# Kernel optimization log

Measured on AMD Instinct MI355X. Metric: run time of the kernel, lower is better.

Reference implementation:

```python
"""Hybrid streaming-encoder trunk (YOCO-style dual path).

Layers 0..N_A-1: macaron half-step SwiGLU -> Griffin recurrent block (causal depthwise conv + RG-LRU) -> macaron half-step SwiGLU.
After the last A layer one shared K/V (differential-attention keys with QK-norm + rotary, values, key-side lambda vectors) is built from the residual stream.
Layers N_A..DEPTH-1: macaron half-step SwiGLU -> differential attention (own queries, shared K/V, chunk-causal mask) -> macaron half-step SwiGLU.

Input  x: (BATCH, SEQ, D_MODEL) float32
Output  : (BATCH, SEQ, D_MODEL)
"""
import math
import jax, jax.numpy as jnp
from jax import lax

D_MODEL = 1024
BATCH = 4
SEQ = 4096
DEPTH = 4

CHUNK = 64
Q_BLOCK = 128
N_A_LAYERS = DEPTH // 2
N_B_LAYERS = DEPTH - N_A_LAYERS
D_FF = 2816
D_RNN = D_MODEL
N_LRU_BLOCKS = 8
LRU_BLOCK = D_RNN // N_LRU_BLOCKS
CONV_WIDTH = 4
LRU_C = 8.0
N_HEADS = 8
HEAD_DIM = D_MODEL // (2 * N_HEADS)
ROPE_THETA = 10000.0
EPS = 1e-6
SUBLN_EPS = 1e-5


def rmsnorm(x, g, eps=EPS):
    xf = x.astype(jnp.float32)
    y = xf * lax.rsqrt(jnp.mean(xf * xf, axis=-1, keepdims=True) + eps)
    return (y * g.astype(jnp.float32)).astype(x.dtype)


def swiglu(h, w_gate, w_up, w_down):
    return (jax.nn.silu(h @ w_gate) * (h @ w_up)) @ w_down


def causal_depthwise_conv(x, w, b):
    S = x.shape[1]
    xp = jnp.pad(x, ((0, 0), (CONV_WIDTH - 1, 0), (0, 0)))
    out = b
    for k in range(CONV_WIDTH):
        out = out + xp[:, k:k + S, :] * w[k]
    return out


def _lru_combine(c1, c2):
    a1, b1 = c1
    a2, b2 = c2
    return a1 * a2, a2 * b1 + b2


def rg_lru(x, w_a, b_a, w_x, b_x, lam):
    B, S, _ = x.shape
    xb = x.reshape(B, S, N_LRU_BLOCKS, LRU_BLOCK)
    gate_a = jnp.einsum('bsnh,nhk->bsnk', xb, w_a).reshape(B, S, D_RNN) + b_a
    gate_x = jnp.einsum('bsnh,nhk->bsnk', xb, w_x).reshape(B, S, D_RNN) + b_x
    r = jax.nn.sigmoid(gate_a.astype(jnp.float32))
    i = jax.nn.sigmoid(gate_x.astype(jnp.float32))
    log_a = -LRU_C * r * jax.nn.softplus(-lam.astype(jnp.float32))
    a = jnp.exp(log_a)
    mult = jnp.sqrt(-jnp.expm1(2.0 * log_a))
    bx = mult * (i * x.astype(jnp.float32))
    _, h = lax.associative_scan(_lru_combine, (a, bx), axis=1)
    return h.astype(x.dtype)


def recurrent_block(h, w_in, conv_w, conv_b, w_a, b_a, w_x, b_x, lam, w_out):
    proj = h @ w_in
    gate, rec = proj[..., :D_RNN], proj[..., D_RNN:]
    rec = causal_depthwise_conv(rec, conv_w, conv_b)
    rec = rg_lru(rec, w_a, b_a, w_x, b_x, lam)
    return (jax.nn.gelu(gate) * rec) @ w_out


def rope_tables(S):
    pos = jnp.arange(S, dtype=jnp.float32)
    inv_freq = ROPE_THETA ** (-jnp.arange(0, HEAD_DIM, 2, dtype=jnp.float32) / HEAD_DIM)
    ang = pos[:, None] * inv_freq[None, :]
    ang = jnp.concatenate([ang, ang], axis=-1)
    return jnp.cos(ang), jnp.sin(ang)


def apply_rope(t, cos, sin):
    tf = t.astype(jnp.float32)
    half = HEAD_DIM // 2
    rot = jnp.concatenate([-tf[..., half:], tf[..., :half]], axis=-1)
    c = cos[None, :, None, None, :]
    s = sin[None, :, None, None, :]
    return (tf * c + rot * s).astype(t.dtype)


def shared_kv(x, kv_norm, w_k, w_v, k_norm, cos, sin):
    B, S, _ = x.shape
    h = rmsnorm(x, kv_norm)
    k = (h @ w_k).reshape(B, S, N_HEADS, 2, HEAD_DIM)
    k = apply_rope(rmsnorm(k, k_norm), cos, sin)
    k = k.transpose(0, 2, 3, 1, 4)
    v = (h @ w_v).reshape(B, S, N_HEADS, 2 * HEAD_DIM).transpose(0, 2, 1, 3)
    return k, v


def diff_attention(h, k, v, w_q, q_norm, lq1, lq2, lk1, lk2, sub_norm, w_o, cos, sin, lambda_init):
    B, S, _ = h.shape
    nb = S // Q_BLOCK
    q = (h @ w_q).reshape(B, S, N_HEADS, 2, HEAD_DIM)
    q = apply_rope(rmsnorm(q, q_norm), cos, sin) * (HEAD_DIM ** -0.5)
    q_blocks = q.reshape(B, nb, Q_BLOCK, N_HEADS, 2, HEAD_DIM).transpose(1, 0, 3, 4, 2, 5)
    lam = (jnp.exp(jnp.sum((lq1 * lk1).astype(jnp.float32)))
           - jnp.exp(jnp.sum((lq2 * lk2).astype(jnp.float32))) + lambda_init)
    key_chunk = jnp.arange(S) // CHUNK
    vf = v.astype(jnp.float32)

    def one_block(args):
        qb, bi = args
        scores = jnp.einsum('bhcqd,bhckd->bhcqk', qb, k, preferred_element_type=jnp.float32)
        q_chunk = (bi * Q_BLOCK + jnp.arange(Q_BLOCK)) // CHUNK
        mask = key_chunk[None, :] <= q_chunk[:, None]
        p = jax.nn.softmax(jnp.where(mask, scores, -jnp.inf), axis=-1)
        attn = p[:, :, 0] - lam * p[:, :, 1]
        return jnp.einsum('bhqk,bhkd->bhqd', attn, vf)

    o = lax.map(one_block, (q_blocks, jnp.arange(nb)))
    o = o.transpose(1, 0, 3, 2, 4).reshape(B, S, N_HEADS, 2 * HEAD_DIM)
    o = rmsnorm(o, sub_norm, SUBLN_EPS) * (1.0 - lambda_init)
    return o.reshape(B, S, D_MODEL).astype(h.dtype) @ w_o


def setup_inputs(seed: int = 0) -> dict:
    key = jax.random.key(seed)
    ks = iter(jax.random.split(key, 64))
    f32 = jnp.float32

    def dense(shape, fan_in):
        return jax.random.normal(next(ks), shape, f32) * (fan_in ** -0.5)

    def gain(shape):
        return 1.0 + 0.02 * jax.random.normal(next(ks), shape, f32)

    def bias(shape):
        return 0.01 * jax.random.normal(next(ks), shape, f32)

    nA, nB = N_A_LAYERS, N_B_LAYERS
    u = jax.random.uniform(next(ks), (nA, D_RNN), f32, 0.9, 0.999)
    a0 = u ** (1.0 / LRU_C)
    rec_lambda = jnp.log(a0) - jnp.log1p(-a0)
    return {
        'x': jax.random.normal(next(ks), (BATCH, SEQ, D_MODEL), f32),
        'ffn1_norm': gain((DEPTH, D_MODEL)),
        'ffn1_w_gate': dense((DEPTH, D_MODEL, D_FF), D_MODEL),
        'ffn1_w_up': dense((DEPTH, D_MODEL, D_FF), D_MODEL),
        'ffn1_w_down': dense((DEPTH, D_FF, D_MODEL), D_FF),
        'ffn2_norm': gain((DEPTH, D_MODEL)),
        'ffn2_w_gate': dense((DEPTH, D_MODEL, D_FF), D_MODEL),
        'ffn2_w_up': dense((DEPTH, D_MODEL, D_FF), D_MODEL),
        'ffn2_w_down': dense((DEPTH, D_FF, D_MODEL), D_FF),
        'mix_norm': gain((DEPTH, D_MODEL)),
        'rec_w_in': dense((nA, D_MODEL, 2 * D_RNN), D_MODEL),
        'rec_conv_w': dense((nA, CONV_WIDTH, D_RNN), CONV_WIDTH),
        'rec_conv_b': bias((nA, D_RNN)),
        'rec_w_a': dense((nA, N_LRU_BLOCKS, LRU_BLOCK, LRU_BLOCK), LRU_BLOCK),
        'rec_b_a': bias((nA, D_RNN)),
        'rec_w_x': dense((nA, N_LRU_BLOCKS, LRU_BLOCK, LRU_BLOCK), LRU_BLOCK),
        'rec_b_x': bias((nA, D_RNN)),
        'rec_lambda': rec_lambda,
        'rec_w_out': dense((nA, D_RNN, D_MODEL), D_RNN),
        'kv_norm': gain((D_MODEL,)),
        'w_k': dense((D_MODEL, 2 * N_HEADS * HEAD_DIM), D_MODEL),
        'w_v': dense((D_MODEL, 2 * N_HEADS * HEAD_DIM), D_MODEL),
        'k_norm': gain((HEAD_DIM,)),
        'lambda_k1': 0.1 * jax.random.normal(next(ks), (HEAD_DIM,), f32),
        'lambda_k2': 0.1 * jax.random.normal(next(ks), (HEAD_DIM,), f32),
        'attn_w_q': dense((nB, D_MODEL, 2 * N_HEADS * HEAD_DIM), D_MODEL),
        'q_norm': gain((nB, HEAD_DIM)),
        'lambda_q1': 0.1 * jax.random.normal(next(ks), (nB, HEAD_DIM), f32),
        'lambda_q2': 0.1 * jax.random.normal(next(ks), (nB, HEAD_DIM), f32),
        'sub_norm': gain((nB, 2 * HEAD_DIM)),
        'attn_w_o': dense((nB, 2 * N_HEADS * HEAD_DIM, D_MODEL), 2 * N_HEADS * HEAD_DIM),
    }


def reference(x, ffn1_norm, ffn1_w_gate, ffn1_w_up, ffn1_w_down,
              ffn2_norm, ffn2_w_gate, ffn2_w_up, ffn2_w_down, mix_norm,
              rec_w_in, rec_conv_w, rec_conv_b, rec_w_a, rec_b_a, rec_w_x, rec_b_x,
              rec_lambda, rec_w_out, kv_norm, w_k, w_v, k_norm, lambda_k1, lambda_k2,
              attn_w_q, q_norm, lambda_q1, lambda_q2, sub_norm, attn_w_o):
    S = x.shape[1]
    cos, sin = rope_tables(S)
    k_shared, v_shared = None, None
    for layer in range(DEPTH):
        if layer == N_A_LAYERS:
            k_shared, v_shared = shared_kv(x, kv_norm, w_k, w_v, k_norm, cos, sin)
        x = x + 0.5 * swiglu(rmsnorm(x, ffn1_norm[layer]), ffn1_w_gate[layer],
                             ffn1_w_up[layer], ffn1_w_down[layer])
        h = rmsnorm(x, mix_norm[layer])
        if layer < N_A_LAYERS:
            a = layer
            x = x + recurrent_block(h, rec_w_in[a], rec_conv_w[a], rec_conv_b[a], rec_w_a[a],
                                    rec_b_a[a], rec_w_x[a], rec_b_x[a], rec_lambda[a], rec_w_out[a])
        else:
            j = layer - N_A_LAYERS
            lambda_init = 0.8 - 0.6 * math.exp(-0.3 * layer)
            x = x + diff_attention(h, k_shared, v_shared, attn_w_q[j], q_norm[j], lambda_q1[j],
                                   lambda_q2[j], lambda_k1, lambda_k2, sub_norm[j], attn_w_o[j],
                                   cos, sin, lambda_init)
        x = x + 0.5 * swiglu(rmsnorm(x, ffn2_norm[layer]), ffn2_w_gate[layer],
                             ffn2_w_up[layer], ffn2_w_down[layer])
    return x
```

## Files before the change

### kernel.hip

```cpp
#include <hip/hip_runtime.h>
#include <hip/hip_cooperative_groups.h>
#include <cstdio>
#include <cstdint>
#include <cmath>
namespace cg = cooperative_groups;
__device__ __forceinline__ float shx(float v, int k, int lane) { return __int_as_float(__builtin_amdgcn_ds_bpermute((lane ^ k) << 2, __float_as_int(v))); }
__device__ __forceinline__ float shl_from(float v, int src) { return __int_as_float(__builtin_amdgcn_ds_bpermute(src << 2, __float_as_int(v))); }
__device__ __forceinline__ unsigned lo4_enc(float x, float hif, unsigned e) { const float inv = (e >= 12u) ? __uint_as_float((265u - e) << 23) : 0.f; float q = rintf((x - hif) * inv) + 8.f; q = fminf(fmaxf(q, 0.f), 15.f); return (unsigned)q; }
__device__ __forceinline__ float lo4_dec(unsigned nib, unsigned e) { const float sc = (e >= 12u) ? __uint_as_float((e - 11u) << 23) : 0.f; return ((float)nib - 8.f) * sc; }
namespace pg8 {
#define PG8_LAS __attribute__((address_space(3)))
typedef unsigned short bf16_t;
typedef short bf16x8 __attribute__((ext_vector_type(8)));
typedef float f32x4 __attribute__((ext_vector_type(4)));
typedef unsigned u32x4 __attribute__((ext_vector_type(4)));
constexpr int BM = 256, BK = 64, HALF = 128, HTB = HALF * BK * 2  , STAGE_BYTES = 8 * HTB, NXCD = 8, WGM = 8;

__host__ __device__ __forceinline__ int lds_byte(int r, int c) { const int st = (r >> 4) * 2 + (c >> 5), rr = r & 15, cc = c & 31, ob = rr * 64 + cc * 2; return st * 1024 + (ob ^ (((ob >> 9) & 1) << 5)); }
__host__ __device__ __forceinline__ void stage_rc(int b, int& R, int& C) { const int st = b / 1024, sb = b % 1024, swz = sb ^ (((sb >> 9) & 1) << 5); R = (st >> 1) * 16 + swz / 64; C = (st & 1) * 32 + (swz % 64) / 2; }
__host__ __device__ __forceinline__ int perm32(int rho) { const int n = rho >> 4, i = rho & 15; return 8 * (i >> 2) + 4 * n + (i & 3); }

struct Unit { int pm, pn; };
struct Gemm { const bf16_t* A; const bf16_t* Bt; int M, N, K; };

// ... 519 lines not shown
        const float hstart = EA * hc + EH;
        hc = TA * hc + TH; Asp *= TA;
        if (PASS == 2) {
#pragma unroll
            for (int mt = 0; mt < 4; ++mt)
#pragma unroll
                for (int r = 0; r < 4; ++r) xl[(16 * mt + r) * 132] = hl[4 * mt + r] + Pm[4 * mt + r] * hstart;
            LDS_BARRIER();
            const f32x4 h00 = *(const LAS f32x4*)(xf + rho0 * 132 + cg8 * 8), h01 = *(const LAS f32x4*)(xf + rho0 * 132 + cg8 * 8 + 4);
            const f32x4 h10 = *(const LAS f32x4*)(xf + rho1 * 132 + cg8 * 8), h11 = *(const LAS f32x4*)(xf + rho1 * 132 + cg8 * 8 + 4);
            u32x4 y0, y1;
            y0.x = cvt_pk_bf16(bf_lo(Gc0.x) * h00[0], bf_hi(Gc0.x) * h00[1]); y0.y = cvt_pk_bf16(bf_lo(Gc0.y) * h00[2], bf_hi(Gc0.y) * h00[3]);
            y0.z = cvt_pk_bf16(bf_lo(Gc0.z) * h01[0], bf_hi(Gc0.z) * h01[1]); y0.w = cvt_pk_bf16(bf_lo(Gc0.w) * h01[2], bf_hi(Gc0.w) * h01[3]);
            y1.x = cvt_pk_bf16(bf_lo(Gc1.x) * h10[0], bf_hi(Gc1.x) * h10[1]); y1.y = cvt_pk_bf16(bf_lo(Gc1.y) * h10[2], bf_hi(Gc1.y) * h10[3]);
            y1.z = cvt_pk_bf16(bf_lo(Gc1.z) * h11[0], bf_hi(Gc1.z) * h11[1]); y1.w = cvt_pk_bf16(bf_lo(Gc1.w) * h11[2], bf_hi(Gc1.w) * h11[3]);
            *(u32x4*)(ybase + (size_t)(ci * 64) * 1024) = y0; *(u32x4*)(ybase + (size_t)(ci * 64 + 1) * 1024) = y1;
        }
    }
#undef SC_LOAD
    if (PASS == 1 && fq == 0) { spanA[(size_t)(b * 8 + sp) * 1024 + ch] = Asp; spanH[(size_t)(b * 8 + sp) * 1024 + ch] = hc; }
    __syncthreads();
}

constexpr int AT_K = 0, AT_V = 9216, AT_BUF = 27648;
__device__ __forceinline__ int crow(int r, int hi) { return (r & 3) + 8 * (r >> 2) + 4 * hi; }
__device__ __forceinline__ void attn_qk(const LAS unsigned char* buf, const bf16x8 (&qf)[4], u32x4 (&pw)[4], float& lsum, const int q, const int hi) {
    const LAS unsigned char* Kb = buf + AT_K;
    f32x16 p0, p1;
#pragma unroll
    for (int r = 0; r < 16; ++r) { p0[r] = 0.f; p1[r] = 0.f; }
    {   bf16x8 kf[4];
        const LAS unsigned char* kq = Kb + q * 144 + hi * 16;
#define AT_KREAD(i) do { kf[(i) & 3] = *(const LAS bf16x8*)(kq + ((i) & 1) * (32 * 144) + ((i) >> 1) * 32); } while (0)
        AT_KREAD(0); AT_KREAD(1); AT_KREAD(2); AT_KREAD(3);
        __builtin_amdgcn_sched_barrier(0);
#pragma unroll
        for (int i = 0; i < 8; ++i) {
            if (i & 1) p1 = __builtin_amdgcn_mfma_f32_32x32x16_bf16(kf[i & 3], qf[i >> 1], p1, 0, 0, 0); else p0 = __builtin_amdgcn_mfma_f32_32x32x16_bf16(kf[i & 3], qf[i >> 1], p0, 0, 0, 0);
            if (i + 4 < 8) AT_KREAD(i + 4);
            __builtin_amdgcn_sched_barrier(0);
        }
#undef AT_KREAD
    }
    __builtin_amdgcn_sched_barrier(0);
    float sa = 0.f, sb = 0.f;
#pragma unroll
    for (int r = 0; r < 16; ++r) { p0[r] = __builtin_amdgcn_exp2f(p0[r]); p1[r] = __builtin_amdgcn_exp2f(p1[r]); sa += p0[r]; sb += p1[r]; }
    lsum += sa + sb;
#pragma unroll
    for (int e = 0; e < 4; ++e) { pw[0][e] = cvt_pk_bf16(p0[2 * e], p0[2 * e + 1]); pw[1][e] = cvt_pk_bf16(p0[8 + 2 * e], p0[8 + 2 * e + 1]); pw[2][e] = cvt_pk_bf16(p1[2 * e], p1[2 * e + 1]); pw[3][e] = cvt_pk_bf16(p1[8 + 2 * e], p1[8 + 2 * e + 1]); }
    __builtin_amdgcn_sched_barrier(0);
}
__device__ __forceinline__ void attn_pv(const LAS unsigned char* buf, const u32x4 (&pw)[4], f32x16 (&o)[4], const int q, const int hi) {
    bf16x8 vf[4];
    const LAS unsigned char* vq = buf + AT_V + q * 144 + hi * 16;
#define AT_VREAD(i) do { vf[(i) & 3] = *(const LAS bf16x8*)(vq + ((i) >> 2) * (32 * 144) + ((i) & 3) * 32); } while (0)
    AT_VREAD(0); AT_VREAD(1); AT_VREAD(2); AT_VREAD(3);
    __builtin_amdgcn_sched_barrier(0);
#pragma unroll
    for (int i = 0; i < 16; ++i) {
        o[i >> 2] = __builtin_amdgcn_mfma_f32_32x32x16_bf16(__builtin_bit_cast(bf16x8, pw[i & 3]), vf[i & 3], o[i >> 2], 0, 0, 0);
        if (i + 4 < 16) AT_VREAD(i + 4);
        __builtin_amdgcn_sched_barrier(0);
    }
#undef AT_VREAD
}
__device__ __forceinline__ void attn_unit(CParams& P, LAS unsigned char* lds, int b, int h, int qb, int j, float lam, float osc, const int tid) {
    const int lane = tid & 63, w = __builtin_amdgcn_readfirstlane(tid >> 6), q = lane & 31, hi = lane >> 5;
    const bf16_t* Q = (const bf16_t*)(P.ws + WS_QO); bf16_t* O = (bf16_t*)(P.ws + WS_O);
    const bf16_t* Kg = (const bf16_t*)(P.ws + WS_K); const bf16_t* VT = (const bf16_t*)(P.ws + WS_VT);
    float* scr = (float*)(P.ws + WS_ASCR) + (size_t)blockIdx.x * 32768;
    const int NT = 4 * qb + 4, mylast = 4 * qb + (w >> 1);
    const int row0 = b * SEQ + qb * 256 + 32 * w;
    const int kr = tid >> 3, kc = tid & 7;
    const int dv0 = tid >> 3, dv1 = (tid + 512) >> 3;
    const int vko = 32 * (kc >> 1) + 8 * (kc & 1);
    f32x16 o[4];
    for (int c = 0; c < 2; ++c) {
        bf16x8 qf[4];
#pragma unroll
        for (int ds = 0; ds < 4; ++ds) qf[ds] = *(const bf16x8*)(Q + (size_t)(row0 + q) * 1024 + h * 128 + c * 64 + 16 * ds + 8 * hi);
#pragma unroll
        for (int d = 0; d < 4; ++d)
#pragma unroll
            for (int r = 0; r < 16; ++r) o[d][r] = 0.f;
        float lsum = 0.f;
        const bf16_t* ksrc = Kg + ((size_t)(b * SEQ + kr)) * 1024 + h * 128 + c * 64 + kc * 8;
        const bf16_t* vsrc0 = VT + ((size_t)((b * 8 + h) * 128 + dv0)) * 4096 + kc * 8;
        const bf16_t* vsrc1 = VT + ((size_t)((b * 8 + h) * 128 + dv1)) * 4096 + kc * 8;
#define AT_LOADSET(S, t) do { rk##S = *(const u32x4*)(ksrc + (size_t)(t) * 65536); rv0##S = *(const u32x4*)(vsrc0 + (t) * 64); rv1##S = *(const u32x4*)(vsrc1 + (t) * 64); } while (0)
#define AT_WRITESET(S, Bp) do { LAS unsigned char* B_ = (Bp); *(LAS u32x4*)(B_ + AT_K + kr * 144 + kc * 16) = rk##S; \
            *(LAS u32x2*)(B_ + AT_V + dv0 * 144 + vko) = (u32x2){rv0##S.x, rv0##S.y}; *(LAS u32x2*)(B_ + AT_V + dv0 * 144 + vko + 16) = (u32x2){rv0##S.z, rv0##S.w}; \
            *(LAS u32x2*)(B_ + AT_V + dv1 * 144 + vko) = (u32x2){rv1##S.x, rv1##S.y}; *(LAS u32x2*)(B_ + AT_V + dv1 * 144 + vko + 16) = (u32x2){rv1##S.z, rv1##S.w}; } while (0)
        u32x4 rkA, rv0A, rv1A, rkB, rv0B, rv1B;
        AT_LOADSET(A, 0); AT_LOADSET(B, 1);
        AT_WRITESET(A, lds);
        LDS_BARRIER();
        u32x4 pw[4];
        int b0 = 0, bm1 = 2 * AT_BUF, bp1 = AT_BUF;
#define AT_HEAD(kt, SL) { const int tn_ = ((kt) + 2 < NT) ? (kt) + 2 : NT - 1; AT_LOADSET(SL, tn_); }
#define AT_TAIL(SW) do { AT_WRITESET(SW, lds + bp1); LDS_BARRIER(); bm1 = b0; b0 = bp1; bp1 = (bp1 == 2 * AT_BUF) ? 0 : bp1 + AT_BUF; } while (0)
        if (w < 4) {
            for (int kt = 0; kt < NT; kt += 2) {
                AT_HEAD(kt, A);
                if (kt <= mylast) { attn_qk(lds + b0, qf, pw, lsum, q, hi); attn_pv(lds + b0, pw, o, q, hi); }
                AT_TAIL(B);
                AT_HEAD(kt + 1, B);
                if (kt + 1 <= mylast) { attn_qk(lds + b0, qf, pw, lsum, q, hi); attn_pv(lds + b0, pw, o, q, hi); }
                AT_TAIL(A); }
        } else {
            for (int kt = 0; kt < NT; kt += 2) {
                AT_HEAD(kt, A);
                if (kt >= 1 && kt - 1 <= mylast) attn_pv(lds + bm1, pw, o, q, hi);
                if (kt <= mylast) attn_qk(lds + b0, qf, pw, lsum, q, hi);
                AT_TAIL(B);
                AT_HEAD(kt + 1, B);
                if (kt <= mylast) attn_pv(lds + bm1, pw, o, q, hi);
                if (kt + 1 <= mylast) attn_qk(lds + b0, qf, pw, lsum, q, hi);
                AT_TAIL(A); }
            if (NT - 1 <= mylast) attn_pv(lds + bm1, pw, o, q, hi);
        }
#undef AT_HEAD
#undef AT_TAIL
#undef AT_LOADSET
#undef AT_WRITESET
        lsum += shx(lsum, 32, lane);
        LAS float* wsf = (LAS float*)(lds + 3 * AT_BUF) + w * 32;
        if (hi == 0) wsf[q] = 1.0f / lsum;
        const LAS float* wl = wsf + 4 * hi;
        float* sp = scr + (size_t)tid * 64;
        if (c == 0) {
#pragma unroll
            for (int r4 = 0; r4 < 4; ++r4) {
                f32x4 li;
#pragma unroll
                for (int e = 0; e < 4; ++e) li[e] = wl[e + 8 * r4];
#pragma unroll
                for (int d = 0; d < 4; ++d) { f32x4 v;
#pragma unroll
                    for (int e = 0; e < 4; ++e) v[e] = o[d][4 * r4 + e] * li[e];
                    *(f32x4*)(sp + d * 16 + 4 * r4) = v; }
            }
        } else {
            const float* gs = P.in[29] + j * 128;
            float gsv[4];
#pragma unroll
            for (int d = 0; d < 4; ++d) gsv[d] = gs[32 * d + q] * osc;
            bf16_t* obase2 = O + (size_t)(row0 + (lane >> 4)) * 1024 + h * 128 + (lane & 15) * 8;
            LAS unsigned char* stg = lds + 84992 + w * 4608;
#pragma unroll
            for (int r4 = 0; r4 < 4; ++r4) {
                f32x4 li, s1[4];
#pragma unroll
                for (int e = 0; e < 4; ++e) li[e] = wl[e + 8 * r4];
#pragma unroll
                for (int d = 0; d < 4; ++d) s1[d] = *(const f32x4*)(sp + d * 16 + 4 * r4);
#pragma unroll
                for (int e = 0; e < 4; ++e) {
                    float df[4]; float sq = 0.f;
#pragma unroll
                    for (int d = 0; d < 4; ++d) { df[d] = s1[d][e] - lam * (o[d][4 * r4 + e] * li[e]); sq += df[d] * df[d]; }
                    sq += shx(sq, 1, lane); sq += shx(sq, 2, lane); sq += shx(sq, 4, lane); sq += shx(sq, 8, lane); sq += shx(sq, 16, lane);
                    const float rinv = __builtin_amdgcn_rsqf(sq * (1.0f / 128.0f) + 1e-5f);
                    LAS unsigned short* sr = (LAS unsigned short*)(stg + ((e + 8 * (r4 & 1) + 4 * hi) * 288) + q * 2);
#pragma unroll
                    for (int d = 0; d < 4; ++d) sr[32 * d] = cvt_bf16(df[d] * rinv * gsv[d]);
                }
                if (r4 & 1) {
                    LDS_WAIT();
#pragma unroll
                    for (int i = 0; i < 4; ++i) {
                        const u32x4 v = *(const LAS u32x4*)(stg + ((lane >> 4) + 4 * i) * 288 + (lane & 15) * 16);
                        bf16_t* op = obase2; asm volatile("" : "+v"(op));
                        *(u32x4*)(op + (size_t)(16 * (r4 >> 1) + 4 * i) * 1024) = v; }
                    LDS_WAIT();
                }
            }
        }
        __syncthreads();
    }
}

#define XB_TMO      128
#define XB_XCNT(j)  (256  + 64 * (j))
#define XB_XSUB(j)  (1280 + 64 * (j))
#define XB_XGEN(j)  (2304 + 64 * (j))
#define XB_TOP      3328
#define XB_TOPGEN   3392
#define XCD_BAR_WORDS 3456
#define XB_SPIN_CAP (1u << 18)

__device__ __forceinline__ unsigned xb_ld(unsigned* p)              { return __hip_atomic_load(p, __ATOMIC_RELAXED, __HIP_MEMORY_SCOPE_AGENT); }
__device__ __forceinline__ unsigned xb_add(unsigned* p, unsigned v) { return __hip_atomic_fetch_add(p, v, __ATOMIC_RELAXED, __HIP_MEMORY_SCOPE_AGENT); }
__device__ __forceinline__ unsigned xb_xcc_id() { return (unsigned)__builtin_amdgcn_s_getreg((3 << 11) | 20) & 0xFu; }
#define XB_SPIN(cond, bar) do { unsigned _sp = 0; while (cond) { __builtin_amdgcn_s_sleep(1); \
    if ((++_sp & 255u) == 0u) { if (xb_ld(&(bar)[XB_TMO])) break; if (_sp > XB_SPIN_CAP) { atomicAdd(&(bar)[XB_TMO], 1u); break; } } } } while (0)

struct XcdBarrier {
    unsigned* bar; unsigned x;
    volatile LAS unsigned* st;
};

__device__ __forceinline__ XcdBarrier xcd_barrier_post(unsigned* bar, volatile LAS unsigned* st) {
// ... 27 lines not shown
        const unsigned gen = old / nloc;
        if (old + 1u == (gen + 1u) * nloc) {
            __builtin_amdgcn_fence(__ATOMIC_RELEASE, "agent");
            asm volatile("s_waitcnt vmcnt(0)" ::: "memory");
            const unsigned og = xb_add(&bar[XB_TOP], 1u);
            const unsigned tg = og / nx;
            if (og + 1u == (tg + 1u) * nx) xb_add(&bar[XB_TOPGEN], 1u);
            else XB_SPIN(xb_ld(&bar[XB_TOPGEN]) == tg, bar);
            __builtin_amdgcn_fence(__ATOMIC_ACQUIRE, "agent");
            xb_add(&bar[XB_XGEN(b.x)], 1u);
            asm volatile("s_waitcnt vmcnt(0)" ::: "memory");
        } else {
            XB_SPIN(xb_ld(&bar[XB_XGEN(b.x)]) == gen, bar);
            __builtin_amdgcn_fence(__ATOMIC_ACQUIRE, "agent");
            asm volatile("s_waitcnt vmcnt(0)" ::: "memory");
        }
    }
    __syncthreads();
}


__device__ __forceinline__ pg8::RsCache make_rs_cache(LAS unsigned char* lds, const float* ss, int N, const int tid) {
    pg8::StaticOrder S; S.init(MROWS, N, (int)gridDim.x, (int)blockIdx.x); pg8::Unit u0; u0.pm = 0; u0.pn = 0; const bool any = S.next(0, u0);
    LAS float* tab = (LAS float*)(lds + 131072 + 1024);
    if (any && tid < 256) tab[tid] = pg8::row_rs(ss, u0.pm * 256 + tid);
    __syncthreads();
    return pg8::RsCache{tab, any ? u0.pm : -1, ss};
}
template <class Epi> __device__ __forceinline__ void run_gemm(LAS unsigned char* lds, const bf16_t* A, const bf16_t* Bt, int N, int K, const Epi& E, const int tid) {
    pg8::Gemm g{A, Bt, MROWS, N, K}; pg8::StaticOrder S; S.init(MROWS, N, (int)gridDim.x, (int)blockIdx.x);
    pg8::gemm_phase<Epi, pg8::StaticOrder, true, true>(lds, g, S, E, tid);
}
enum { OP_PRO = 0, OP_UP, OP_DOWN, OP_RECIN, OP_SCAN1, OP_SCAN2, OP_RECOUT, OP_KV, OP_QG, OP_ATTN, OP_WO };
constexpr int N_STEPS = 32;

__global__ void __launch_bounds__(NTHREADS) mega_fwd(Params P0) {
    extern __shared__ __attribute__((aligned(16))) unsigned char lds_raw[];
    LAS unsigned char* lds = (LAS unsigned char*)lds_raw;
    cg::grid_group grid = cg::this_grid();
    volatile LAS unsigned* bar_st = (volatile LAS unsigned*)(lds + 131072 + 256);
    if (threadIdx.x < 2) bar_st[threadIdx.x] = 0u;
    __syncthreads();
    XcdBarrier xbar = xcd_barrier_post((unsigned*)(P0.ws + WS_BAR), bar_st);
    const int wave_s = __builtin_amdgcn_readfirstlane(threadIdx.x >> 6);
    auto mk_tid = [&]() -> int { unsigned z = 0u; asm volatile("" : "+v"(z)); return (wave_s << 6) + (int)__builtin_amdgcn_mbcnt_hi(~0u, __builtin_amdgcn_mbcnt_lo(~0u, z)); };
#define MK_TID() mk_tid()
    const int G = gridDim.x, bx = blockIdx.x, vcu = (G % 8 == 0) ? (bx % 8) * (G / 8) + bx / 8 : bx;
    for (int st = P0.ph_lo; st < P0.ph_hi; ++st) {
        int op, layer = 0, f = 0;
        if (st == 0) op = OP_PRO;
        else if (st <= 16) { const int k = (st - 1) & 7; layer = (st - 1) >> 3; f = layer * 2 + (k >= 6);
            op = (k == 0 || k == 6) ? OP_UP : (k == 1 || k == 7) ? OP_DOWN : (k == 2) ? OP_RECIN : (k == 3) ? OP_SCAN1 : (k == 4) ? OP_SCAN2 : OP_RECOUT; }
        else if (st == 17) { op = OP_KV; layer = 2; }
        else { const int q = st - 18, k = q % 7; layer = 2 + q / 7; f = layer * 2 + (k >= 5);
            op = (k == 0 || k == 5) ? OP_UP : (k == 1 || k == 6) ? OP_DOWN : (k == 2) ? OP_QG : (k == 3) ? OP_ATTN : OP_WO; }
        if (st > P0.ph_lo && st != 18) { if (P0.rep_mask & 0x4000) grid.sync(); else xcd_barrier(xbar, MK_TID() == 0); if (P0.rep_mask & 0x8000) { xcd_barrier(xbar, MK_TID() == 0); xcd_barrier(xbar, MK_TID() == 0); } }
        const int a = layer, jl = layer - 2;
#ifndef OPMASK
#define OPMASK 0xFFFF
#endif
#define HAS(o) ((OPMASK >> (o)) & 1)
#ifndef PROBE_REP_MASK
#define PROBE_REP_MASK 0
#endif
        const int nrep = ((P0.rep_mask >> op) & 1) ? 2 : 1;
        for (int rep = 0; rep < nrep; ++rep) {
        if (rep) xcd_barrier(xbar, MK_TID() == 0);
        int tid = MK_TID(); asm volatile("" : "+v"(tid));
        CParams* Pp = (CParams*)__builtin_amdgcn_kernarg_segment_ptr(); asm volatile("" : "+s"(Pp)); CParams& P = *Pp;
        unsigned char* ws = P.ws; asm volatile("" : "+s"(ws));
        bf16_t* XB = (bf16_t*)(ws + WS_XB); float* ss = (float*)(ws + WS_SS); bf16_t* HB = (bf16_t*)(ws + WS_H);
        switch (op) {
        case OP_PRO: if (HAS(0)) prologue(P, lds, vcu, G, tid); break;
        case OP_UP: if (HAS(1)) { pg8::EpiSwiglu E{HB, make_rs_cache(lds, ss, 5632, tid)}; run_gemm(lds, XB, (const bf16_t*)(ws + WS_W + (size_t)f * W_FFN_STRIDE), 5632, 1024, E, tid);
            if (f < 7 && G == 256 && rep == 0) {
                if (bx >= 128) { const int lane = tid & 63, wave = __builtin_amdgcn_readfirstlane(tid >> 6); LAS float* scr = (LAS float*)(lds + wave * 16384);
                    for (int it = (bx - 128) * NWAVES + wave; it < 4224; it += 128 * NWAVES) ffn_item(P, f + 1, it, scr, lane); }
            } else if (f < 7 && rep == 0) { const int lane = tid & 63, wave = __builtin_amdgcn_readfirstlane(tid >> 6); LAS float* scr = (LAS float*)(lds + wave * 16384);
                for (int it = vcu * NWAVES + wave; it < 4224; it += G * NWAVES) ffn_item(P, f + 1, it, scr, lane); }
        } break;
        case OP_DOWN: case OP_RECOUT: case OP_WO: if (HAS(2)) {
            const bf16_t* A = (op == OP_DOWN) ? HB : (op == OP_RECOUT) ? (const bf16_t*)(ws + WS_Y) : (const bf16_t*)(ws + WS_O);
            const bf16_t* Bt = (op == OP_DOWN) ? (const bf16_t*)(ws + WS_W + (size_t)f * W_FFN_STRIDE + W_FFN_DN) : (op == OP_RECOUT) ? (const bf16_t*)(ws + W_REC + (size_t)a * W_REC_STRIDE + W_REC_OUT) : (const bf16_t*)(ws + W_O + (size_t)jl * 2 * MiB);
            pg8::EpiResid E{(st == N_STEPS - 1) ? P.out : nullptr, XB, (unsigned char*)(ws + WS_XL), ss, (op == OP_DOWN) ? 0.5f : 1.0f}; run_gemm(lds, A, Bt, 1024, (op == OP_DOWN) ? 2816 : 1024, E, tid); } break;
        case OP_RECIN: if (HAS(3)) { pg8::EpiRecIn E{(bf16_t*)(ws + WS_GG), (bf16_t*)(ws + WS_REC), make_rs_cache(lds, ss, 2048, tid)}; run_gemm(lds, XB, (const bf16_t*)(ws + W_REC + (size_t)a * W_REC_STRIDE), 2048, 1024, E, tid); } break;
        case OP_SCAN1: if (HAS(4)) for (int u = vcu; u < 256; u += G) scan_unit<1>(P, lds, a, u >> 6, (u >> 3) & 7, u & 7, tid); break;
        case OP_SCAN2: if (HAS(5)) for (int u = vcu; u < 256; u += G) scan_unit<2>(P, lds, a, u >> 6, (u >> 3) & 7, u & 7, tid); break;
        case OP_KV: case OP_QG: if (HAS(7)) {
            const bool kv = (op == OP_KV);
            pg8::EpiQK E{kv ? (bf16_t*)(ws + WS_K) : (bf16_t*)(ws + WS_QO), (bf16_t*)(ws + WS_VT), make_rs_cache(lds, ss, kv ? 2048 : 1024, tid), kv ? P.in[22] : P.in[26] + jl * 64, (const float*)(ws + WS_COS), (const float*)(ws + WS_SIN), kv ? 1.0f : 0.125f * 1.4426950408889634f};
            run_gemm(lds, XB, kv ? (const bf16_t*)(ws + W_KV) : (const bf16_t*)(ws + W_Q + (size_t)jl * 2 * MiB), kv ? 2048 : 1024, 1024, E, tid); } break;
        case OP_ATTN: if (HAS(9)) {
            const int lane = tid & 63;
            const float q1 = P.in[27][jl * 64 + lane], q2 = P.in[28][jl * 64 + lane], k1 = P.in[23][lane], k2 = P.in[24][lane];
            const float linit = jl ? P.linit[1] : P.linit[0];
            const float lam = __uint_as_float(__builtin_amdgcn_readfirstlane(__float_as_uint(__expf(wave_sum(q1 * k1, lane)) - __expf(wave_sum(q2 * k2, lane)) + linit)));
            for (int pr = vcu; pr < 256; pr += G) { const int bh = pr >> 3, s = pr & 7;
                attn_unit(P, lds, bh >> 3, bh & 7, 15 - s, jl, lam, 1.0f - linit, tid);
                attn_unit(P, lds, bh >> 3, bh & 7, s, jl, lam, 1.0f - linit, tid); }
        } break;
        }
        }
    }
}

#ifndef MK_PER_STEP
#define MK_PER_STEP 0
#endif
extern "C" void kernel_launch(void* const* d_in, const int* in_sizes, int n_in, void* d_out, int out_size, void* d_ws, size_t ws_size, hipStream_t stream) {
    static int grid = 0;
    if (grid == 0) {
        int dev = 0, cus = 0, per_cu = 0;
        if (n_in != 31 || out_size != MROWS * DM || ws_size < WS_END) { fprintf(stderr, "kernel_launch: unexpected shapes (n_in %d out %d ws %zu)\n", n_in, out_size, ws_size); grid = -1; return; }
        hipGetDevice(&dev); hipDeviceGetAttribute(&cus, hipDeviceAttributeMultiprocessorCount, dev);
        hipFuncSetAttribute((const void*)mega_fwd, hipFuncAttributeMaxDynamicSharedMemorySize, LDS_BYTES);
        hipOccupancyMaxActiveBlocksPerMultiprocessor(&per_cu, (const void*)mega_fwd, NTHREADS, LDS_BYTES);
        (void)hipGetLastError();
        if (per_cu < 1) per_cu = 1;
        grid = cus * 1;
        if (grid <= 0) grid = 256;
    }
    if (grid < 0) return;
// ... 16 lines not shown
```

Before: 3.505 ms.

## Fuse both differential-attention maps into one K/V pass with LDS-staged queries

The attention unit now computes both softmax maps (the two 64-dim query/key halves) in a single sweep over the key tiles, loading each V tile once and sharing it between the two maps instead of running two separate passes over K/V. Queries are staged in LDS per wave instead of being held in registers. The first map's normalized output is no longer spilled to a global scratch buffer; the two accumulators are combined directly in registers. The old split-wave software pipeline is replaced by a simpler double-buffered loop where waves past their causal limit only help load tiles. This doubles accumulator register pressure and raises LDS use per block, which could reduce occupancy or cause spills.

```diff
diff --git a/kernel.hip b/kernel.hip
--- a/kernel.hip
+++ b/kernel.hip
@@ -565,163 +565,145 @@
     __syncthreads();
 }
 
-constexpr int AT_K = 0, AT_V = 9216, AT_BUF = 27648;
+constexpr int AT_K1 = 0, AT_K2 = 9216, AT_V = 18432, AT_BUF = 36864, AT_Q = 2 * AT_BUF, AT_QW = 8704;
 __device__ __forceinline__ int crow(int r, int hi) { return (r & 3) + 8 * (r >> 2) + 4 * hi; }
-__device__ __forceinline__ void attn_qk(const LAS unsigned char* buf, const bf16x8 (&qf)[4], u32x4 (&pw)[4], float& lsum, const int q, const int hi) {
-    const LAS unsigned char* Kb = buf + AT_K;
-    f32x16 p0, p1;
-#pragma unroll
-    for (int r = 0; r < 16; ++r) { p0[r] = 0.f; p1[r] = 0.f; }
-    {   bf16x8 kf[4];
-        const LAS unsigned char* kq = Kb + q * 144 + hi * 16;
-#define AT_KREAD(i) do { kf[(i) & 3] = *(const LAS bf16x8*)(kq + ((i) & 1) * (32 * 144) + ((i) >> 1) * 32); } while (0)
-        AT_KREAD(0); AT_KREAD(1); AT_KREAD(2); AT_KREAD(3);
+__device__ __forceinline__ void attn_map(const LAS unsigned char* Kb, const LAS unsigned char* Vb, const LAS unsigned char* Qc, f32x16 (&o)[4], float& lsum, const int q, const int hi) {
+    u32x4 pw[4];
+    const LAS unsigned char* kq = Kb + q * 144 + hi * 16;
+#pragma unroll
+    for (int blk = 0; blk < 2; ++blk) {
+        f32x16 p;
+#pragma unroll
+        for (int r = 0; r < 16; ++r) p[r] = 0.f;
+        bf16x8 kf[2], qf[2];
+#define AT_KQ(ds) do { kf[(ds) & 1] = *(const LAS bf16x8*)(kq + blk * (32 * 144) + (ds) * 32); qf[(ds) & 1] = *(const LAS bf16x8*)(Qc + (ds) * 32); } while (0)
+        AT_KQ(0); AT_KQ(1);
         __builtin_amdgcn_sched_barrier(0);
 #pragma unroll
-        for (int i = 0; i < 8; ++i) {
-            if (i & 1) p1 = __builtin_amdgcn_mfma_f32_32x32x16_bf16(kf[i & 3], qf[i >> 1], p1, 0, 0, 0); else p0 = __builtin_amdgcn_mfma_f32_32x32x16_bf16(kf[i & 3], qf[i >> 1], p0, 0, 0, 0);
-            if (i + 4 < 8) AT_KREAD(i + 4);
+        for (int ds = 0; ds < 4; ++ds) { p = __builtin_amdgcn_mfma_f32_32x32x16_bf16(kf[ds & 1], qf[ds & 1], p, 0, 0, 0); if (ds + 2 < 4) AT_KQ(ds + 2); __builtin_amdgcn_sched_barrier(0); }
+#undef AT_KQ
+        float sa = 0.f;
+#pragma unroll
+        for (int r = 0; r < 16; ++r) { p[r] = __builtin_amdgcn_exp2f(p[r]); sa += p[r]; }
+        lsum += sa;
+#pragma unroll
+        for (int e = 0; e < 4; ++e) { pw[2 * blk][e] = cvt_pk_bf16(p[2 * e], p[2 * e + 1]); pw[2 * blk + 1][e] = cvt_pk_bf16(p[8 + 2 * e], p[8 + 2 * e + 1]); }
+        __builtin_amdgcn_sched_barrier(0);
+    }
+    {   bf16x8 vf[3];
+        const LAS unsigned char* vq = Vb + q * 144 + hi * 16;
+#define AT_VREAD(i) do { vf[(i) % 3] = *(const LAS bf16x8*)(vq + ((i) >> 2) * (32 * 144) + ((i) & 3) * 32); } while (0)
+        AT_VREAD(0); AT_VREAD(1); AT_VREAD(2);
+        __builtin_amdgcn_sched_barrier(0);
+#pragma unroll
+        for (int i = 0; i < 16; ++i) {
+            o[i >> 2] = __builtin_amdgcn_mfma_f32_32x32x16_bf16(__builtin_bit_cast(bf16x8, pw[i & 3]), vf[i % 3], o[i >> 2], 0, 0, 0);
+            if (i + 3 < 16) AT_VREAD(i + 3);
             __builtin_amdgcn_sched_barrier(0);
         }
-#undef AT_KREAD
-    }
-    __builtin_amdgcn_sched_barrier(0);
-    float sa = 0.f, sb = 0.f;
-#pragma unroll
-    for (int r = 0; r < 16; ++r) { p0[r] = __builtin_amdgcn_exp2f(p0[r]); p1[r] = __builtin_amdgcn_exp2f(p1[r]); sa += p0[r]; sb += p1[r]; }
-    lsum += sa + sb;
-#pragma unroll
-    for (int e = 0; e < 4; ++e) { pw[0][e] = cvt_pk_bf16(p0[2 * e], p0[2 * e + 1]); pw[1][e] = cvt_pk_bf16(p0[8 + 2 * e], p0[8 + 2 * e + 1]); pw[2][e] = cvt_pk_bf16(p1[2 * e], p1[2 * e + 1]); pw[3][e] = cvt_pk_bf16(p1[8 + 2 * e], p1[8 + 2 * e + 1]); }
-    __builtin_amdgcn_sched_barrier(0);
-}
-__device__ __forceinline__ void attn_pv(const LAS unsigned char* buf, const u32x4 (&pw)[4], f32x16 (&o)[4], const int q, const int hi) {
-    bf16x8 vf[4];
-    const LAS unsigned char* vq = buf + AT_V + q * 144 + hi * 16;
-#define AT_VREAD(i) do { vf[(i) & 3] = *(const LAS bf16x8*)(vq + ((i) >> 2) * (32 * 144) + ((i) & 3) * 32); } while (0)
-    AT_VREAD(0); AT_VREAD(1); AT_VREAD(2); AT_VREAD(3);
-    __builtin_amdgcn_sched_barrier(0);
-#pragma unroll
-    for (int i = 0; i < 16; ++i) {
-        o[i >> 2] = __builtin_amdgcn_mfma_f32_32x32x16_bf16(__builtin_bit_cast(bf16x8, pw[i & 3]), vf[i & 3], o[i >> 2], 0, 0, 0);
-        if (i + 4 < 16) AT_VREAD(i + 4);
-        __builtin_amdgcn_sched_barrier(0);
-    }
 #undef AT_VREAD
-}
-__device__ __forceinline__ void attn_unit(CParams& P, LAS unsigned char* lds, int b, int h, int qb, int j, float lam, float osc, const int tid) {
+    }
+}
+__device__ __forceinline__ void attn_unit(CParams& P, LAS unsigned char* lds, int b, int h, int qb, int j, float lam, float linit, const int tid_in) {
+    int tid = tid_in; asm volatile("" : "+v"(tid));
     const int lane = tid & 63, w = __builtin_amdgcn_readfirstlane(tid >> 6), q = lane & 31, hi = lane >> 5;
     const bf16_t* Q = (const bf16_t*)(P.ws + WS_QO); bf16_t* O = (bf16_t*)(P.ws + WS_O);
     const bf16_t* Kg = (const bf16_t*)(P.ws + WS_K); const bf16_t* VT = (const bf16_t*)(P.ws + WS_VT);
-    float* scr = (float*)(P.ws + WS_ASCR) + (size_t)blockIdx.x * 32768;
     const int NT = 4 * qb + 4, mylast = 4 * qb + (w >> 1);
     const int row0 = b * SEQ + qb * 256 + 32 * w;
-    const int kr = tid >> 3, kc = tid & 7;
-    const int dv0 = tid >> 3, dv1 = (tid + 512) >> 3;
-    const int vko = 32 * (kc >> 1) + 8 * (kc & 1);
-    f32x16 o[4];
-    for (int c = 0; c < 2; ++c) {
-        bf16x8 qf[4];
-#pragma unroll
-        for (int ds = 0; ds < 4; ++ds) qf[ds] = *(const bf16x8*)(Q + (size_t)(row0 + q) * 1024 + h * 128 + c * 64 + 16 * ds + 8 * hi);
-#pragma unroll
-        for (int d = 0; d < 4; ++d)
-#pragma unroll
-            for (int r = 0; r < 16; ++r) o[d][r] = 0.f;
-        float lsum = 0.f;
-        const bf16_t* ksrc = Kg + ((size_t)(b * SEQ + kr)) * 1024 + h * 128 + c * 64 + kc * 8;
-        const bf16_t* vsrc0 = VT + ((size_t)((b * 8 + h) * 128 + dv0)) * 4096 + kc * 8;
-        const bf16_t* vsrc1 = VT + ((size_t)((b * 8 + h) * 128 + dv1)) * 4096 + kc * 8;
-#define AT_LOADSET(S, t) do { rk##S = *(const u32x4*)(ksrc + (size_t)(t) * 65536); rv0##S = *(const u32x4*)(vsrc0 + (t) * 64); rv1##S = *(const u32x4*)(vsrc1 + (t) * 64); } while (0)
-#define AT_WRITESET(S, Bp) do { LAS unsigned char* B_ = (Bp); *(LAS u32x4*)(B_ + AT_K + kr * 144 + kc * 16) = rk##S; \
-            *(LAS u32x2*)(B_ + AT_V + dv0 * 144 + vko) = (u32x2){rv0##S.x, rv0##S.y}; *(LAS u32x2*)(B_ + AT_V + dv0 * 144 + vko + 16) = (u32x2){rv0##S.z, rv0##S.w}; \
-            *(LAS u32x2*)(B_ + AT_V + dv1 * 144 + vko) = (u32x2){rv1##S.x, rv1##S.y}; *(LAS u32x2*)(B_ + AT_V + dv1 * 144 + vko + 16) = (u32x2){rv1##S.z, rv1##S.w}; } while (0)
-        u32x4 rkA, rv0A, rv1A, rkB, rv0B, rv1B;
-        AT_LOADSET(A, 0); AT_LOADSET(B, 1);
-        AT_WRITESET(A, lds);
+    LAS unsigned char* Qw = lds + AT_Q + w * AT_QW;
+    {
+        const bf16_t* qsrc = Q + (size_t)(row0 + (lane >> 4)) * 1024 + h * 128 + (lane & 15) * 8;
+        u32x4 qv[8];
+#pragma unroll
+        for (int i = 0; i < 8; ++i) qv[i] = *(const u32x4*)(qsrc + (size_t)(4 * i) * 1024);
+#pragma unroll
+        for (int i = 0; i < 8; ++i) *(LAS u32x4*)(Qw + ((lane >> 4) + 4 * i) * 272 + (lane & 15) * 16) = qv[i];
+    }
+    const LAS unsigned char* Qc0 = Qw + q * 272 + hi * 16;
+    f32x16 o1[4], o2[4];
+#pragma unroll
+    for (int d = 0; d < 4; ++d)
+#pragma unroll
+        for (int r = 0; r < 16; ++r) { o1[d][r] = 0.f; o2[d][r] = 0.f; }
+    float l1 = 0.f, l2 = 0.f;
+#define AT_ADDR() \
+    const int kr = tid >> 4, kc16 = tid & 15; \
+    const unsigned koff = (unsigned)(((b * SEQ + kr) * 1024 + h * 128 + kc16 * 8) * 2);          \
+    const int kdst = ((kc16 < 8) ? AT_K1 : AT_K2) + kr * 144 + (kc16 & 7) * 16;              \
+    const int dv0 = tid >> 3, kc = tid & 7; \
+    const unsigned voff = (unsigned)((((b * 8 + h) * 128 + dv0) * 4096 + kc * 8) * 2);           \
+    const int vdst = AT_V + dv0 * 144 + 32 * (kc >> 1) + 8 * (kc & 1);
+    u32x4 rk0, rk1, rv0, rv1;
+#define AT_LOAD(t) do { const unsigned ko_ = koff + (unsigned)(t) * 131072u, vo_ = voff + (unsigned)(t) * 128u; \
+        rk0 = *(const u32x4*)((const char*)Kg + ko_); rk1 = *(const u32x4*)((const char*)Kg + (ko_ + 65536u)); \
+        rv0 = *(const u32x4*)((const char*)VT + vo_); rv1 = *(const u32x4*)((const char*)VT + (vo_ + 524288u)); } while (0)
+#define AT_WRITE(Bp) do { LAS unsigned char* B_ = (Bp); *(LAS u32x4*)(B_ + kdst) = rk0; *(LAS u32x4*)(B_ + kdst + 32 * 144) = rk1; \
+        *(LAS u32x2*)(B_ + vdst) = (u32x2){rv0.x, rv0.y}; *(LAS u32x2*)(B_ + vdst + 16) = (u32x2){rv0.z, rv0.w}; \
+        *(LAS u32x2*)(B_ + vdst + 64 * 144) = (u32x2){rv1.x, rv1.y}; *(LAS u32x2*)(B_ + vdst + 64 * 144 + 16) = (u32x2){rv1.z, rv1.w}; } while (0)
+    {   AT_ADDR()
+        AT_LOAD(0);
+        AT_WRITE(lds);
         LDS_BARRIER();
-        u32x4 pw[4];
-        int b0 = 0, bm1 = 2 * AT_BUF, bp1 = AT_BUF;
-#define AT_HEAD(kt, SL) { const int tn_ = ((kt) + 2 < NT) ? (kt) + 2 : NT - 1; AT_LOADSET(SL, tn_); }
-#define AT_TAIL(SW) do { AT_WRITESET(SW, lds + bp1); LDS_BARRIER(); bm1 = b0; b0 = bp1; bp1 = (bp1 == 2 * AT_BUF) ? 0 : bp1 + AT_BUF; } while (0)
-        if (w < 4) {
-            for (int kt = 0; kt < NT; kt += 2) {
-                AT_HEAD(kt, A);
-                if (kt <= mylast) { attn_qk(lds + b0, qf, pw, lsum, q, hi); attn_pv(lds + b0, pw, o, q, hi); }
-                AT_TAIL(B);
-                AT_HEAD(kt + 1, B);
-                if (kt + 1 <= mylast) { attn_qk(lds + b0, qf, pw, lsum, q, hi); attn_pv(lds + b0, pw, o, q, hi); }
-                AT_TAIL(A); }
-        } else {
-            for (int kt = 0; kt < NT; kt += 2) {
-                AT_HEAD(kt, A);
-                if (kt >= 1 && kt - 1 <= mylast) attn_pv(lds + bm1, pw, o, q, hi);
-                if (kt <= mylast) attn_qk(lds + b0, qf, pw, lsum, q, hi);
-                AT_TAIL(B);
-                AT_HEAD(kt + 1, B);
-                if (kt <= mylast) attn_pv(lds + bm1, pw, o, q, hi);
-                if (kt + 1 <= mylast) attn_qk(lds + b0, qf, pw, lsum, q, hi);
-                AT_TAIL(A); }
-            if (NT - 1 <= mylast) attn_pv(lds + bm1, pw, o, q, hi);
-        }
-#undef AT_HEAD
-#undef AT_TAIL
-#undef AT_LOADSET
-#undef AT_WRITESET
-        lsum += shx(lsum, 32, lane);
-        LAS float* wsf = (LAS float*)(lds + 3 * AT_BUF) + w * 32;
-        if (hi == 0) wsf[q] = 1.0f / lsum;
-        const LAS float* wl = wsf + 4 * hi;
-        float* sp = scr + (size_t)tid * 64;
-        if (c == 0) {
-#pragma unroll
-            for (int r4 = 0; r4 < 4; ++r4) {
-                f32x4 li;
-#pragma unroll
-                for (int e = 0; e < 4; ++e) li[e] = wl[e + 8 * r4];
-#pragma unroll
-                for (int d = 0; d < 4; ++d) { f32x4 v;
-#pragma unroll
-                    for (int e = 0; e < 4; ++e) v[e] = o[d][4 * r4 + e] * li[e];
-                    *(f32x4*)(sp + d * 16 + 4 * r4) = v; }
-            }
-        } else {
-            const float* gs = P.in[29] + j * 128;
-            float gsv[4];
-#pragma unroll
-            for (int d = 0; d < 4; ++d) gsv[d] = gs[32 * d + q] * osc;
-            bf16_t* obase2 = O + (size_t)(row0 + (lane >> 4)) * 1024 + h * 128 + (lane & 15) * 8;
-            LAS unsigned char* stg = lds + 84992 + w * 4608;
-#pragma unroll
-            for (int r4 = 0; r4 < 4; ++r4) {
-                f32x4 li, s1[4];
-#pragma unroll
-                for (int e = 0; e < 4; ++e) li[e] = wl[e + 8 * r4];
-#pragma unroll
-                for (int d = 0; d < 4; ++d) s1[d] = *(const f32x4*)(sp + d * 16 + 4 * r4);
-#pragma unroll
-                for (int e = 0; e < 4; ++e) {
-                    float df[4]; float sq = 0.f;
-#pragma unroll
-                    for (int d = 0; d < 4; ++d) { df[d] = s1[d][e] - lam * (o[d][4 * r4 + e] * li[e]); sq += df[d] * df[d]; }
-                    sq += shx(sq, 1, lane); sq += shx(sq, 2, lane); sq += shx(sq, 4, lane); sq += shx(sq, 8, lane); sq += shx(sq, 16, lane);
-                    const float rinv = __builtin_amdgcn_rsqf(sq * (1.0f / 128.0f) + 1e-5f);
-                    LAS unsigned short* sr = (LAS unsigned short*)(stg + ((e + 8 * (r4 & 1) + 4 * hi) * 288) + q * 2);
-#pragma unroll
-                    for (int d = 0; d < 4; ++d) sr[32 * d] = cvt_bf16(df[d] * rinv * gsv[d]);
-                }
-                if (r4 & 1) {
-                    LDS_WAIT();
-#pragma unroll
-                    for (int i = 0; i < 4; ++i) {
-                        const u32x4 v = *(const LAS u32x4*)(stg + ((lane >> 4) + 4 * i) * 288 + (lane & 15) * 16);
-                        bf16_t* op = obase2; asm volatile("" : "+v"(op));
-                        *(u32x4*)(op + (size_t)(16 * (r4 >> 1) + 4 * i) * 1024) = v; }
-                    LDS_WAIT();
-                }
-            }
-        }
-        __syncthreads();
-    }
+        for (int kt = 0; kt <= mylast; ++kt) {
+            { const int tn_ = (kt + 1 < NT) ? kt + 1 : NT - 1; AT_LOAD(tn_); }
+            const LAS unsigned char* B_ = lds + (kt & 1) * AT_BUF;
+            attn_map(B_ + AT_K1, B_ + AT_V, Qc0, o1, l1, q, hi);
+            attn_map(B_ + AT_K2, B_ + AT_V, Qc0 + 128, o2, l2, q, hi);
+            AT_WRITE(lds + ((kt + 1) & 1) * AT_BUF);
+            LDS_BARRIER();
+        }
+    }
+    { unsigned z_ = 0u; asm volatile("" : "+v"(z_)); tid = (w << 6) + (int)__builtin_amdgcn_mbcnt_hi(~0u, __builtin_amdgcn_mbcnt_lo(~0u, z_)); }
+    {   AT_ADDR()
+        for (int kt = mylast + 1; kt < NT; ++kt) {
+            { const int tn_ = (kt + 1 < NT) ? kt + 1 : NT - 1; AT_LOAD(tn_); }
+            AT_WRITE(lds + ((kt + 1) & 1) * AT_BUF);
+            LDS_BARRIER();
+        }
+    }
+#undef AT_ADDR
+#undef AT_LOAD
+#undef AT_WRITE
+    asm volatile("" : "+v"(tid));
+    const int lane_e = tid & 63, q_e = lane_e & 31, hi_e = lane_e >> 5;
+    l1 += shx(l1, 32, lane_e); l2 += shx(l2, 32, lane_e);
+    LAS float* wl = (LAS float*)(Qw + 4608);
+    if (hi_e == 0) { wl[q_e] = 1.0f / l1; wl[32 + q_e] = -lam / l2; }
+    const LAS float* wlh = wl + 4 * hi_e;
+    const float* gs = P.in[29] + j * 128;
+    float gsv[4];
+#pragma unroll
+    for (int d = 0; d < 4; ++d) gsv[d] = gs[32 * d + q_e] * (1.0f - linit);
+    bf16_t* obase2 = O + (size_t)(row0 + (lane_e >> 4)) * 1024 + h * 128 + (lane_e & 15) * 8;
+    LAS unsigned char* stg = Qw;
+#pragma unroll
+    for (int r4 = 0; r4 < 4; ++r4) {
+        f32x4 la, lb;
+#pragma unroll
+        for (int e = 0; e < 4; ++e) { la[e] = wlh[e + 8 * r4]; lb[e] = wlh[32 + e + 8 * r4]; }
+#pragma unroll
+        for (int e = 0; e < 4; ++e) {
+            float df[4]; float sq = 0.f;
+#pragma unroll
+            for (int d = 0; d < 4; ++d) { df[d] = o1[d][4 * r4 + e] * la[e] + o2[d][4 * r4 + e] * lb[e]; sq += df[d] * df[d]; }
+            sq += shx(sq, 1, lane_e); sq += shx(sq, 2, lane_e); sq += shx(sq, 4, lane_e); sq += shx(sq, 8, lane_e); sq += shx(sq, 16, lane_e);
+            const float rinv = __builtin_amdgcn_rsqf(sq * (1.0f / 128.0f) + 1e-5f);
+            LAS unsigned short* sr = (LAS unsigned short*)(stg + ((e + 8 * (r4 & 1) + 4 * hi_e) * 288) + q_e * 2);
+#pragma unroll
+            for (int d = 0; d < 4; ++d) sr[32 * d] = cvt_bf16(df[d] * rinv * gsv[d]);
+        }
+        if (r4 & 1) {
+            LDS_WAIT();
+#pragma unroll
+            for (int i = 0; i < 4; ++i) {
+                const u32x4 v = *(const LAS u32x4*)(stg + ((lane_e >> 4) + 4 * i) * 288 + (lane_e & 15) * 16);
+                bf16_t* op = obase2; asm volatile("" : "+v"(op));
+                *(u32x4*)(op + (size_t)(16 * (r4 >> 1) + 4 * i) * 1024) = v; }
+            LDS_WAIT();
+        }
+    }
+    __syncthreads();
 }
 
 #define XB_TMO      128
@@ -795,7 +777,7 @@
 
 __device__ __forceinline__ pg8::RsCache make_rs_cache(LAS unsigned char* lds, const float* ss, int N, const int tid) {
     pg8::StaticOrder S; S.init(MROWS, N, (int)gridDim.x, (int)blockIdx.x); pg8::Unit u0; u0.pm = 0; u0.pn = 0; const bool any = S.next(0, u0);
-    LAS float* tab = (LAS float*)(lds + 131072 + 1024);
+    LAS float* tab = (LAS float*)(lds + LDS_BYTES - 1024);
     if (any && tid < 256) tab[tid] = pg8::row_rs(ss, u0.pm * 256 + tid);
     __syncthreads();
     return pg8::RsCache{tab, any ? u0.pm : -1, ss};
@@ -811,7 +793,7 @@
     extern __shared__ __attribute__((aligned(16))) unsigned char lds_raw[];
     LAS unsigned char* lds = (LAS unsigned char*)lds_raw;
     cg::grid_group grid = cg::this_grid();
-    volatile LAS unsigned* bar_st = (volatile LAS unsigned*)(lds + 131072 + 256);
+    volatile LAS unsigned* bar_st = (volatile LAS unsigned*)(lds + LDS_BYTES - 2048);
     if (threadIdx.x < 2) bar_st[threadIdx.x] = 0u;
     __syncthreads();
     XcdBarrier xbar = xcd_barrier_post((unsigned*)(P0.ws + WS_BAR), bar_st);
@@ -839,38 +821,37 @@
         const int nrep = ((P0.rep_mask >> op) & 1) ? 2 : 1;
         for (int rep = 0; rep < nrep; ++rep) {
         if (rep) xcd_barrier(xbar, MK_TID() == 0);
-        int tid = MK_TID(); asm volatile("" : "+v"(tid));
-        CParams* Pp = (CParams*)__builtin_amdgcn_kernarg_segment_ptr(); asm volatile("" : "+s"(Pp)); CParams& P = *Pp;
-        unsigned char* ws = P.ws; asm volatile("" : "+s"(ws));
-        bf16_t* XB = (bf16_t*)(ws + WS_XB); float* ss = (float*)(ws + WS_SS); bf16_t* HB = (bf16_t*)(ws + WS_H);
+#define STEP_LOCALS() int tid = MK_TID(); asm volatile("" : "+v"(tid)); CParams* Pp = (CParams*)__builtin_amdgcn_kernarg_segment_ptr(); asm volatile("" : "+s"(Pp)); CParams& P = *Pp; \
+        unsigned char* ws = P.ws; asm volatile("" : "+s"(ws)); bf16_t* XB = (bf16_t*)(ws + WS_XB); float* ss = (float*)(ws + WS_SS); bf16_t* HB = (bf16_t*)(ws + WS_H); (void)XB; (void)ss; (void)HB; (void)tid;
         switch (op) {
-        case OP_PRO: if (HAS(0)) prologue(P, lds, vcu, G, tid); break;
-        case OP_UP: if (HAS(1)) { pg8::EpiSwiglu E{HB, make_rs_cache(lds, ss, 5632, tid)}; run_gemm(lds, XB, (const bf16_t*)(ws + WS_W + (size_t)f * W_FFN_STRIDE), 5632, 1024, E, tid);
+        case OP_PRO: if (HAS(0)) { STEP_LOCALS() prologue(P, lds, vcu, G, tid); } break;
+        case OP_UP: if (HAS(1)) { STEP_LOCALS() pg8::EpiSwiglu E{HB, make_rs_cache(lds, ss, 5632, tid)}; run_gemm(lds, XB, (const bf16_t*)(ws + WS_W + (size_t)f * W_FFN_STRIDE), 5632, 1024, E, tid);
             if (f < 7 && G == 256 && rep == 0) {
                 if (bx >= 128) { const int lane = tid & 63, wave = __builtin_amdgcn_readfirstlane(tid >> 6); LAS float* scr = (LAS float*)(lds + wave * 16384);
                     for (int it = (bx - 128) * NWAVES + wave; it < 4224; it += 128 * NWAVES) ffn_item(P, f + 1, it, scr, lane); }
             } else if (f < 7 && rep == 0) { const int lane = tid & 63, wave = __builtin_amdgcn_readfirstlane(tid >> 6); LAS float* scr = (LAS float*)(lds + wave * 16384);
                 for (int it = vcu * NWAVES + wave; it < 4224; it += G * NWAVES) ffn_item(P, f + 1, it, scr, lane); }
         } break;
-        case OP_DOWN: case OP_RECOUT: case OP_WO: if (HAS(2)) {
+        case OP_DOWN: case OP_RECOUT: case OP_WO: if (HAS(2)) { STEP_LOCALS()
             const bf16_t* A = (op == OP_DOWN) ? HB : (op == OP_RECOUT) ? (const bf16_t*)(ws + WS_Y) : (const bf16_t*)(ws + WS_O);
             const bf16_t* Bt = (op == OP_DOWN) ? (const bf16_t*)(ws + WS_W + (size_t)f * W_FFN_STRIDE + W_FFN_DN) : (op == OP_RECOUT) ? (const bf16_t*)(ws + W_REC + (size_t)a * W_REC_STRIDE + W_REC_OUT) : (const bf16_t*)(ws + W_O + (size_t)jl * 2 * MiB);
-            pg8::EpiResid E{(st == N_STEPS - 1) ? P.out : nullptr, XB, (unsigned char*)(ws + WS_XL), ss, (op == OP_DOWN) ? 0.5f : 1.0f}; run_gemm(lds, A, Bt, 1024, (op == OP_DOWN) ? 2816 : 1024, E, tid); } break;
-        case OP_RECIN: if (HAS(3)) { pg8::EpiRecIn E{(bf16_t*)(ws + WS_GG), (bf16_t*)(ws + WS_REC), make_rs_cache(lds, ss, 2048, tid)}; run_gemm(lds, XB, (const bf16_t*)(ws + W_REC + (size_t)a * W_REC_STRIDE), 2048, 1024, E, tid); } break;
-        case OP_SCAN1: if (HAS(4)) for (int u = vcu; u < 256; u += G) scan_unit<1>(P, lds, a, u >> 6, (u >> 3) & 7, u & 7, tid); break;
-        case OP_SCAN2: if (HAS(5)) for (int u = vcu; u < 256; u += G) scan_unit<2>(P, lds, a, u >> 6, (u >> 3) & 7, u & 7, tid); break;
-        case OP_KV: case OP_QG: if (HAS(7)) {
+            pg8::EpiResid E{(st == N_STEPS - 1) ? P.out : nullptr, XB, (unsigned char*)(ws + WS_XL), ss, __uint_as_float((op == OP_DOWN) ? 0x3f000000u : 0x3f800000u)}; run_gemm(lds, A, Bt, 1024, (op == OP_DOWN) ? 2816 : 1024, E, tid); } break;
+        case OP_RECIN: if (HAS(3)) { STEP_LOCALS() pg8::EpiRecIn E{(bf16_t*)(ws + WS_GG), (bf16_t*)(ws + WS_REC), make_rs_cache(lds, ss, 2048, tid)}; run_gemm(lds, XB, (const bf16_t*)(ws + W_REC + (size_t)a * W_REC_STRIDE), 2048, 1024, E, tid); } break;
+        case OP_SCAN1: if (HAS(4)) { STEP_LOCALS() for (int u = vcu; u < 256; u += G) scan_unit<1>(P, lds, a, u >> 6, (u >> 3) & 7, u & 7, tid); } break;
+        case OP_SCAN2: if (HAS(5)) { STEP_LOCALS() for (int u = vcu; u < 256; u += G) scan_unit<2>(P, lds, a, u >> 6, (u >> 3) & 7, u & 7, tid); } break;
+        case OP_KV: case OP_QG: if (HAS(7)) { STEP_LOCALS()
             const bool kv = (op == OP_KV);
             pg8::EpiQK E{kv ? (bf16_t*)(ws + WS_K) : (bf16_t*)(ws + WS_QO), (bf16_t*)(ws + WS_VT), make_rs_cache(lds, ss, kv ? 2048 : 1024, tid), kv ? P.in[22] : P.in[26] + jl * 64, (const float*)(ws + WS_COS), (const float*)(ws + WS_SIN), kv ? 1.0f : 0.125f * 1.4426950408889634f};
             run_gemm(lds, XB, kv ? (const bf16_t*)(ws + W_KV) : (const bf16_t*)(ws + W_Q + (size_t)jl * 2 * MiB), kv ? 2048 : 1024, 1024, E, tid); } break;
-        case OP_ATTN: if (HAS(9)) {
-            const int lane = tid & 63;
+        case OP_ATTN: if (HAS(9)) { STEP_LOCALS()
+            const int tid_a = MK_TID();
+            const int lane = tid_a & 63;
             const float q1 = P.in[27][jl * 64 + lane], q2 = P.in[28][jl * 64 + lane], k1 = P.in[23][lane], k2 = P.in[24][lane];
             const float linit = jl ? P.linit[1] : P.linit[0];
             const float lam = __uint_as_float(__builtin_amdgcn_readfirstlane(__float_as_uint(__expf(wave_sum(q1 * k1, lane)) - __expf(wave_sum(q2 * k2, lane)) + linit)));
             for (int pr = vcu; pr < 256; pr += G) { const int bh = pr >> 3, s = pr & 7;
-                attn_unit(P, lds, bh >> 3, bh & 7, 15 - s, jl, lam, 1.0f - linit, tid);
-                attn_unit(P, lds, bh >> 3, bh & 7, s, jl, lam, 1.0f - linit, tid); }
+#pragma unroll 1
+                for (int uu = 0; uu < 2; ++uu) attn_unit(P, lds, bh >> 3, bh & 7, uu ? s : 15 - s, jl, lam, linit, tid_a); }
         } break;
         }
         }
```

Measured after the change: 3.377 ms. -3.6%, faster.
